# Optimization experiments

Measured on AMD Instinct MI355X. Metric: run time of the kernel, lower is better.

The kernel has to match this reference:

```python
"""Hybrid YOCO-style decoder trunk: multi-scale pooling layers followed by
sliding-window GQA layers with attention sinks that share one K/V.

Inputs:
  x          (BATCH, SEQ, D_MODEL) float32 residual stream
  positions  (BATCH, SEQ) int32 token positions (used for rotary)
  parameters as built in setup_inputs()
Output:
  (BATCH, SEQ, D_MODEL) residual stream after DEPTH layers

Layers 0..N_A-1 : x += PostNorm(PoolMixer(PreNorm(x)));  x += PostNorm(ConvGLU(PreNorm(x)))
Shared K/V      : computed once from the stream after layer N_A-1 (incl. its FFN)
Layers N_A..    : x += PostNorm(SWA_sinks(Wq PreNorm(x), shared K, V));  x += PostNorm(ConvGLU(PreNorm(x)))
"""
import math
import jax, jax.numpy as jnp
from jax import lax

D_MODEL = 1024
BATCH = 8
SEQ = 4096
DEPTH = 4

N_A = DEPTH // 2
N_B = DEPTH - N_A
POOL_WINDOWS = (2, 4, 8, 16)
N_POOL_GROUPS = len(POOL_WINDOWS)
GROUP_CH = D_MODEL // N_POOL_GROUPS
HEAD_DIM = 64
N_Q_HEADS = D_MODEL // HEAD_DIM
N_KV_HEADS = 4
Q_PER_KV = N_Q_HEADS // N_KV_HEADS
WINDOW = 128
BLOCK = 128
ROPE_THETA = 10000.0
ATTN_SCALE = 1.0 / math.sqrt(HEAD_DIM)
NEG_INF = -1e30
D_FF = 2816
CONV_WIDTH = 3
RMS_EPS = 1e-6


def rms_norm(x, g):
    xf = x.astype(jnp.float32)
    y = xf * lax.rsqrt(jnp.mean(xf * xf, axis=-1, keepdims=True) + RMS_EPS)
    return (y * g.astype(jnp.float32)).astype(x.dtype)


def pool_mixer(h, w_pool, scale):
    """Per channel group: causal trailing mean over window w (count excludes padding) minus token,
    then per-group linear map and per-channel scale. h: (B,S,D)."""
    B, S, D = h.shape
    hf = h.astype(jnp.float32)
    csum = jnp.concatenate([jnp.zeros((B, 1, D), jnp.float32), jnp.cumsum(hf, axis=1)], axis=1)
    t = jnp.arange(1, S + 1)
    diffs = []
    for gi, w in enumerate(POOL_WINDOWS):
        sl = slice(gi * GROUP_CH, (gi + 1) * GROUP_CH)
        lo = jnp.maximum(t - w, 0)
        cnt = jnp.minimum(t, w).astype(jnp.float32)
        mean = (csum[:, 1:, sl] - csum[:, lo, sl]) / cnt[None, :, None]
        diffs.append(mean - hf[..., sl])
    d = jnp.stack(diffs, axis=2).astype(h.dtype)
    y = jnp.einsum('bsgc,gcd->bsgd', d, w_pool).reshape(B, S, D)
    return y * scale


def conv_glu_ffn(h, w_in, conv_w, conv_b, w_out):
    """Up-projection -> causal depthwise conv (width 3) -> GeGLU -> down-projection."""
    S = h.shape[1]
    u = h @ w_in
    up = jnp.pad(u, ((0, 0), (CONV_WIDTH - 1, 0), (0, 0)))
    u = sum(conv_w[k] * up[:, k:k + S] for k in range(CONV_WIDTH)) + conv_b
    gate, val = jnp.split(u, 2, axis=-1)
    return (jax.nn.gelu(gate, approximate=True) * val) @ w_out


def rope(x, cos, sin):
    """x: (B,S,H,Dh); cos/sin: (B,S,1,Dh/2). Half-split rotation over the full head dim."""
    xf = x.astype(jnp.float32)
    x1, x2 = jnp.split(xf, 2, axis=-1)
    return jnp.concatenate([x1 * cos - x2 * sin, x2 * cos + x1 * sin], axis=-1).astype(x.dtype)


def rope_tables(positions):
    inv_freq = 1.0 / (ROPE_THETA ** (jnp.arange(0, HEAD_DIM, 2, dtype=jnp.float32) / HEAD_DIM))
    ang = positions.astype(jnp.float32)[..., None] * inv_freq
    return jnp.cos(ang)[:, :, None, :], jnp.sin(ang)[:, :, None, :]


def band_blocks(t):
    """(B,S,Hkv,Dh) -> (B,nb,2*BLOCK,Hkv,Dh): previous block concatenated with own block."""
    B, S = t.shape[:2]
    nb = S // BLOCK
    tb = t.reshape(B, nb, BLOCK, N_KV_HEADS, HEAD_DIM)
    prev = jnp.pad(tb, ((0, 0), (1, 0), (0, 0), (0, 0), (0, 0)))[:, :-1]
    return jnp.concatenate([prev, tb], axis=2).astype(jnp.float32)


def swa_sink_attention(q, kk, vv, sinks):
    """q: (B,S,Hq,Dh) rotated; kk/vv: banded shared keys/values (B,nb,2*BLOCK,Hkv,Dh);
    sinks: (Hq,) per-head sink logits. Causal window of WINDOW keys (t-WINDOW < s <= t)."""
    B, S = q.shape[:2]
    nb = S // BLOCK
    qb = q.reshape(B, nb, BLOCK, N_KV_HEADS, Q_PER_KV, HEAD_DIM).astype(jnp.float32) * ATTN_SCALE
    s = jnp.einsum('bnqhgd,bnkhd->bnhgqk', qb, kk)
    qi = jnp.arange(BLOCK)[:, None]
    kj = jnp.arange(2 * BLOCK)[None, :]
    rel = BLOCK + qi - kj
    blk = jnp.arange(nb)[:, None, None]
    valid = (rel >= 0) & (rel < WINDOW) & (blk * BLOCK + kj - BLOCK >= 0)
    s = jnp.where(valid[None, :, None, None], s, NEG_INF)
    sink = sinks.astype(jnp.float32).reshape(N_KV_HEADS, Q_PER_KV)[None, None, :, :, None, None]
    m = jnp.maximum(jnp.max(s, axis=-1, keepdims=True), sink)
    p = jnp.exp(s - m)
    denom = jnp.sum(p, axis=-1) + jnp.exp(sink - m)[..., 0]
    o = jnp.einsum('bnhgqk,bnkhd->bnhgqd', p, vv) / denom[..., None]
    o = o.transpose(0, 1, 4, 2, 3, 5).reshape(B, S, N_Q_HEADS * HEAD_DIM)
    return o.astype(q.dtype)


def setup_inputs(seed: int = 0) -> dict:
    key = jax.random.key(seed)
    ks = jax.random.split(key, 20)
    f32 = jnp.float32
    D, F = D_MODEL, D_FF
    HQD, HKVD = N_Q_HEADS * HEAD_DIM, N_KV_HEADS * HEAD_DIM

    def gain(k, shape):
        return 1.0 + 0.05 * jax.random.normal(k, shape, f32)

    x = jax.random.normal(ks[0], (BATCH, SEQ, D), f32)
    positions = jnp.broadcast_to(jnp.arange(SEQ, dtype=jnp.int32)[None, :], (BATCH, SEQ))
    return {
        "x": x,
        "positions": positions,
        "mix_pre_g": gain(ks[1], (DEPTH, D)),
        "mix_post_g": gain(ks[2], (DEPTH, D)),
        "pool_w": jax.random.normal(ks[3], (N_A, N_POOL_GROUPS, GROUP_CH, GROUP_CH), f32) * GROUP_CH ** -0.5,
        "pool_scale": 1.0 + 0.1 * jax.random.normal(ks[4], (N_A, D), f32),
        "kv_norm_g": gain(ks[5], (D,)),
        "w_kv": jax.random.normal(ks[6], (D, 2 * HKVD), f32) * D ** -0.5,
        "w_q": jax.random.normal(ks[7], (N_B, D, HQD), f32) * D ** -0.5,
        "w_o": jax.random.normal(ks[8], (N_B, HQD, D), f32) * HQD ** -0.5,
        "sinks": jax.random.normal(ks[9], (N_B, N_Q_HEADS), f32),
        "ffn_pre_g": gain(ks[10], (DEPTH, D)),
        "ffn_post_g": gain(ks[11], (DEPTH, D)),
        "ffn_w_in": jax.random.normal(ks[12], (DEPTH, D, 2 * F), f32) * D ** -0.5,
        "ffn_conv_w": jax.random.normal(ks[13], (DEPTH, CONV_WIDTH, 2 * F), f32) * CONV_WIDTH ** -0.5,
        "ffn_conv_b": 0.01 * jax.random.normal(ks[14], (DEPTH, 2 * F), f32),
        "ffn_w_out": jax.random.normal(ks[15], (DEPTH, F, D), f32) * F ** -0.5,
    }


def reference(x, positions, mix_pre_g, mix_post_g, pool_w, pool_scale, kv_norm_g, w_kv,
              w_q, w_o, sinks, ffn_pre_g, ffn_post_g, ffn_w_in, ffn_conv_w, ffn_conv_b, ffn_w_out):
    B, S, D = x.shape
    cos, sin = rope_tables(positions)
    kk = vv = None
    for layer in range(DEPTH):
        h = rms_norm(x, mix_pre_g[layer])
        if layer < N_A:
            m = pool_mixer(h, pool_w[layer], pool_scale[layer])
        else:
            if layer == N_A:
                hkv = rms_norm(x, kv_norm_g)
                kv = (hkv @ w_kv).reshape(B, S, 2, N_KV_HEADS, HEAD_DIM)
                k_shared = rope(kv[:, :, 0], cos, sin)
                kk, vv = band_blocks(k_shared), band_blocks(kv[:, :, 1])
            j = layer - N_A
            q = rope((h @ w_q[j]).reshape(B, S, N_Q_HEADS, HEAD_DIM), cos, sin)
            m = swa_sink_attention(q, kk, vv, sinks[j]) @ w_o[j]
        x = x + rms_norm(m, mix_post_g[layer])
        f = conv_glu_ffn(rms_norm(x, ffn_pre_g[layer]), ffn_w_in[layer], ffn_conv_w[layer],
                         ffn_conv_b[layer], ffn_w_out[layer])
        x = x + rms_norm(f, ffn_post_g[layer])
    return x
```

## Files before the change

kernel.hip:

```cpp
#include <hip/hip_runtime.h>
#include <hip/hip_cooperative_groups.h>
#include <cstdio>
#include <cstdint>
#include <cmath>
namespace cg = cooperative_groups;

#define LAS __attribute__((address_space(3)))
#define PG8_LAS LAS
typedef unsigned short bf16_t;
typedef short bf16x8 __attribute__((ext_vector_type(8)));
typedef float f32x4 __attribute__((ext_vector_type(4)));
typedef float f32x16 __attribute__((ext_vector_type(16)));
typedef unsigned u32x4 __attribute__((ext_vector_type(4)));
typedef unsigned u32x2 __attribute__((ext_vector_type(2)));
typedef float f32x2_t __attribute__((ext_vector_type(2)));
typedef __bf16 bf16x2_t __attribute__((ext_vector_type(2)));

constexpr int D = 1024, BATCH = 8, SEQ = 4096, M = BATCH * SEQ, DEPTH = 4, NA = 2, FF = 2816, FF2 = 5632;
constexpr int HD = 64, NQH = 16, NKVH = 4, NQKV = 1536;
constexpr float RMS_EPS = 1e-6f;
constexpr float LOG2E = 1.4426950408889634f;

__device__ __forceinline__ unsigned pk2(float lo, float hi) { f32x2_t v = {lo, hi}; bf16x2_t b = __builtin_convertvector(v, bf16x2_t); return __builtin_bit_cast(unsigned, b); }
typedef _Float16 h16x2 __attribute__((ext_vector_type(2)));
// ... 1 lines not shown
__device__ __forceinline__ float h_lo(unsigned u) { return (float)__builtin_bit_cast(h16x2, u).x; }
__device__ __forceinline__ float h_hi(unsigned u) { return (float)__builtin_bit_cast(h16x2, u).y; }
__device__ __forceinline__ float bf_lo(unsigned u) { return __builtin_bit_cast(float, u << 16); }
__device__ __forceinline__ float bf_hi(unsigned u) { return __builtin_bit_cast(float, u & 0xffff0000u); }
template <int CTRL> __device__ __forceinline__ float dppf(float old, float src) {
    return __builtin_bit_cast(float, __builtin_amdgcn_update_dpp(__builtin_bit_cast(int, old), __builtin_bit_cast(int, src), CTRL, 0xf, 0xf, false));
}
constexpr int DPP_SHR1 = 0x111, DPP_SHR2 = 0x112, DPP_ROR1 = 0x121, DPP_ROR2 = 0x122;
__device__ __forceinline__ float gelu_tanh(float x) {
    const float c1 = -2.0f * 0.7978845608028654f * LOG2E, c2 = c1 * 0.044715f;
    const float t = x * (c1 + c2 * x * x);
    const float e = __builtin_amdgcn_exp2f(t);
    return x * __builtin_amdgcn_rcpf(1.0f + e);
}

namespace pg8 {
constexpr int BM = 256, BK = 64, HALF = 128, HTB = HALF * BK * 2  , STAGE_BYTES = 8 * HTB, NXCD = 8, WGM = 8;
__host__ __device__ __forceinline__ int lds_byte(int r, int c) { const int st = (r >> 4) * 2 + (c >> 5), rr = r & 15, cc = c & 31, ob = rr * 64 + cc * 2; return st * 1024 + (ob ^ (((ob >> 9) & 1) << 5)); }
__host__ __device__ __forceinline__ void stage_rc(int b, int& R, int& C) { const int st = b / 1024, sb = b % 1024, swz = sb ^ (((sb >> 9) & 1) << 5); R = (st >> 1) * 16 + swz / 64; C = (st & 1) * 32 + (swz % 64) / 2; }
__host__ __device__ __forceinline__ int perm32(int rho) { const int n = rho >> 4, i = rho & 15; return 8 * (i >> 2) + 4 * n + (i & 3); }

struct Unit { int pm, pn; };
struct Gemm { const bf16_t* A; const bf16_t* Bt; int lda, ldb, K, acol; };

struct StaticOrder {
    int nM, nN, nwg, G, c;
    __host__ __device__ void init(int M_, int N_, int G_, int c_) { nM = M_ / BM; nN = N_ / BM; nwg = nM * nN; G = G_; c = c_; }
    __host__ __device__ bool next(int i, Unit& u) const {
        const long L = (long)i * G + c; if (L >= nwg) return false;
        int wgid = (int)L; { const int q = nwg / NXCD, r = nwg % NXCD, xcd = wgid % NXCD, off = wgid / NXCD; wgid = (xcd < r ? xcd * (q + 1) : r * (q + 1) + (xcd - r) * q) + off; }
// ... 38 lines not shown
            }
            __builtin_amdgcn_fence(__ATOMIC_ACQUIRE, "agent");
        }
        asm volatile("s_waitcnt vmcnt(0) lgkmcnt(0)" ::: "memory"); __builtin_amdgcn_s_barrier(); asm volatile("" ::: "memory");
        if (lane < 32) {
            const float* slot = xbuf + (size_t)(u.pm * BM + row) * 4; float q = 0.f;
#pragma unroll
            for (int t = 0; t < 4; ++t) q += __hip_atomic_load(slot + t, __ATOMIC_RELAXED, __HIP_MEMORY_SCOPE_AGENT);
            S[row] = 1.0f / sqrtf(q * (1.0f / 1024.0f) + RMS_EPS);
        }
        asm volatile("s_waitcnt lgkmcnt(0)" ::: "memory"); __builtin_amdgcn_s_barrier(); asm volatile("" ::: "memory");
    }
};
struct EpiResNorm {
    static constexpr bool PERM = false, AFTER_DRAIN = false, APERM = false;
    const void* xsrc; void* xdst; int src16, dst16; bf16_t* xn; const float* g; RowStats st1, st2;
    __device__ __forceinline__ void operator()(f32x4 (&acc)[2][2][4][2], const Unit& u, int wr, int wc, int fr_in, int fq_in, LAS unsigned char* xl) const {
        unsigned ones = ~0u; asm volatile("" : "+s"(ones));
        int lane = __builtin_amdgcn_mbcnt_hi(ones, __builtin_amdgcn_mbcnt_lo(ones, 0u)); asm volatile("" : "+v"(lane));
        const int fr = lane & 15, fq = lane >> 4; (void)fr_in; (void)fq_in;
        const int wid = wr * 4 + wc;
        const LAS float* S = (const LAS float*)(xl + 4096);
        const int col0 = u.pn * BM + wc * 32 + 4 * fq;
        u32x4 pre[2][2][2][2];
#define RN_LOAD(slot, ai_, mh) do { _Pragma("unroll") for (int mm = 0; mm < 2; ++mm) { const size_t off_ = (size_t)(u.pm * BM + (ai_) * HALF + wr * 64 + ((mh) * 2 + mm) * 16 + fr) * D + col0; \
            _Pragma("unroll") for (int bj = 0; bj < 2; ++bj) _Pragma("unroll") for (int n = 0; n < 2; ++n) { \
                if (src16) { const u32x2 h_ = *(const u32x2*)((const unsigned short*)xsrc + off_ + bj * HALF + n * 16); pre[slot][mm][bj][n] = (u32x4){h_.x, h_.y, 0u, 0u}; } \
                else pre[slot][mm][bj][n] = *(const u32x4*)((const float*)xsrc + off_ + bj * HALF + n * 16); } } } while (0)
#define RN_APPLY(slot, ai_, mh) do { _Pragma("unroll") for (int mm = 0; mm < 2; ++mm) { const int m_ = (mh) * 2 + mm; const int r_ = (ai_) * HALF + wr * 64 + m_ * 16 + fr; const float sr_ = S[r_]; \
            const size_t off_ = (size_t)(u.pm * BM + r_) * D + col0; \
            _Pragma("unroll") for (int bj = 0; bj < 2; ++bj) _Pragma("unroll") for (int n = 0; n < 2; ++n) { const u32x4 p_ = pre[slot][mm][bj][n]; \
                const f32x4 xs_ = src16 ? (f32x4){h_lo(p_.x), h_hi(p_.x), h_lo(p_.y), h_hi(p_.y)} : __builtin_bit_cast(f32x4, p_); \
                const f32x4 x1_ = xs_ + acc[ai_][bj][m_][n] * sr_ * *(const f32x4*)(g + col0 + bj * HALF + n * 16); acc[ai_][bj][m_][n] = x1_; \
                if (dst16) { u32x2 w_; w_.x = pkh2(x1_[0], x1_[1]); w_.y = pkh2(x1_[2], x1_[3]); *(u32x2*)((unsigned short*)xdst + off_ + bj * HALF + n * 16) = w_; } \
                else *(f32x4*)((float*)xdst + off_ + bj * HALF + n * 16) = x1_; } \
            asm volatile("" : "+v"(acc[ai_][0][m_][0]), "+v"(acc[ai_][0][m_][1]), "+v"(acc[ai_][1][m_][0]), "+v"(acc[ai_][1][m_][1])); } } while (0)
        RN_LOAD(0, 0, 0);
        st1.run(acc, u, wr, wc, fr, fq, xl, wid, lane);
        {
            RN_LOAD(1, 0, 1);
            RN_APPLY(0, 0, 0); asm volatile("" ::: "memory");
            RN_LOAD(0, 1, 0);
            RN_APPLY(1, 0, 1); asm volatile("" ::: "memory");
            RN_LOAD(1, 1, 1);
            RN_APPLY(0, 1, 0); asm volatile("" ::: "memory");
            RN_APPLY(1, 1, 1); asm volatile("" ::: "memory");
        }
#undef RN_LOAD
#undef RN_APPLY
        if (xn) {
            st2.run(acc, u, wr, wc, fr, fq, xl, wid, lane);
#pragma unroll
            for (int ai = 0; ai < 2; ++ai)
#pragma unroll
                for (int m = 0; m < 4; ++m) { const int r = ai * HALF + wr * 64 + m * 16 + fr; const float sr = S[r]; const size_t off = (size_t)(u.pm * BM + r) * D + col0;
#pragma unroll
                    for (int bj = 0; bj < 2; ++bj)
#pragma unroll
                        for (int n = 0; n < 2; ++n) { const f32x4 x1 = acc[ai][bj][m][n]; u32x2 w; w.x = pk2(x1[0] * sr, x1[1] * sr); w.y = pk2(x1[2] * sr, x1[3] * sr); *(u32x2*)(xn + off + bj * HALF + n * 16) = w; } }
        }
    }
};

struct EpiQKV {
    static constexpr bool PERM = true, AFTER_DRAIN = false, APERM = false;
    bf16_t* Q; bf16_t* Kb; bf16_t* Vt; const float* cs; const float* sn;
    __device__ __forceinline__ void operator()(f32x4 (&acc)[2][2][4][2], const Unit& u, int wr, int wc, int fr, int fq, LAS unsigned char*) const {
        if (u.pn <= 4) {
            bf16_t* base; int ld, head;
            if (u.pn < 4) { base = Q; ld = D; head = u.pn * 4 + wc; } else { base = Kb; ld = 256; head = wc; }
#pragma unroll
            for (int ai = 0; ai < 2; ++ai)
#pragma unroll
                for (int m = 0; m < 4; ++m) {
                    const int row = u.pm * BM + ai * HALF + wr * 64 + m * 16 + fr;
                    const float* cp = cs + (size_t)row * 32 + 8 * fq; const float* sp = sn + (size_t)row * 32 + 8 * fq;
                    u32x4 w1, w2;
#pragma unroll
                    for (int n = 0; n < 2; ++n) {
                        const f32x4 c = *(const f32x4*)(cp + 4 * n), s = *(const f32x4*)(sp + 4 * n);
                        const f32x4 x1 = acc[ai][0][m][n], x2 = acc[ai][1][m][n];
                        const f32x4 o1 = x1 * c - x2 * s, o2 = x2 * c + x1 * s;
// ... 15 lines not shown
                    for (int bj = 0; bj < 2; ++bj)
#pragma unroll
                        for (int n = 0; n < 2; ++n)
#pragma unroll
                            for (int e = 0; e < 4; ++e) {
                                const int c = bj * HALF + wc * 32 + 8 * fq + 4 * n + e, hk = c >> 6, d = c & 63;
                                Vt[((size_t)((b * NKVH + hk) * HD + d)) * SEQ + s] = (bf16_t)(pk2(acc[ai][bj][m][n][e], 0.f) & 0xffffu);
                            }
                }
        }
    }
};

struct EpiGlu {
    static constexpr bool PERM = true, AFTER_DRAIN = false, APERM = true;
    bf16_t* Aout; const float* cw; const float* cb; float* side;
    __device__ __forceinline__ void operator()(f32x4 (&acc)[2][2][4][2], const Unit& u, int wr, int wc, int fr, int fq, LAS unsigned char* xl) const {
        LAS f32x4* X = (LAS f32x4*)xl;
        const int tc0 = wc * 32 + 8 * fq;
        f32x4 W[2][8];
#define GLU_LOADW(n) do { const int c0 = u.pn * 128 + tc0 + 4 * (n); \
            W[n][0] = *(const f32x4*)(cw + c0); W[n][1] = *(const f32x4*)(cw + FF2 + c0); W[n][2] = *(const f32x4*)(cw + 2 * FF2 + c0); W[n][3] = *(const f32x4*)(cb + c0); \
            W[n][4] = *(const f32x4*)(cw + FF + c0); W[n][5] = *(const f32x4*)(cw + FF2 + FF + c0); W[n][6] = *(const f32x4*)(cw + 2 * FF2 + FF + c0); W[n][7] = *(const f32x4*)(cb + FF + c0); } while (0)
        GLU_LOADW(0);
        if (fr == 15) {
#pragma unroll
            for (int ai = 0; ai < 2; ++ai)
#pragma unroll
                for (int bj = 0; bj < 2; ++bj)
#pragma unroll
                    for (int n = 0; n < 2; ++n) { X[((ai * 2 + wr) * 2 + 0) * 64 + ((bj * HALF + tc0 + 4 * n) >> 2)] = acc[ai][bj][2][n]; X[((ai * 2 + wr) * 2 + 1) * 64 + ((bj * HALF + tc0 + 4 * n) >> 2)] = acc[ai][bj][3][n]; }
        }
        if (wr == 0 && fr == 0) {
#pragma unroll
            for (int bj = 0; bj < 2; ++bj)
#pragma unroll
                for (int n = 0; n < 2; ++n) { *(f32x4*)(side + ((size_t)(u.pm * 4 + 0)) * FF2 + u.pn * 256 + bj * HALF + tc0 + 4 * n) = acc[0][bj][0][n]; *(f32x4*)(side + ((size_t)(u.pm * 4 + 1)) * FF2 + u.pn * 256 + bj * HALF + tc0 + 4 * n) = acc[0][bj][1][n]; }
        }
        if (wr == 1 && fr == 15) {
// ... 202 lines not shown
}

__device__ __forceinline__ void transpose_item(const float* W, int ldw, int k0, int n0, bf16_t* WT, int ldo, int orow0, const float* gk, const float* gn, float cst, LAS float* scr, int lane) {
#pragma unroll 8
    for (int i = 0; i < 32; ++i) { const int kk = 2 * i + (lane >> 5); float v = W[(size_t)(k0 + kk) * ldw + n0 + (lane & 31)]; if (gk) v *= gk[k0 + kk]; scr[kk * 33 + (lane & 31)] = v; }
    asm volatile("s_waitcnt lgkmcnt(0)" ::: "memory");
    const int c = lane & 7;
#pragma unroll
    for (int j = 0; j < 4; ++j) { const int n = (lane >> 3) + 8 * j; const LAS float* s = scr + (8 * c) * 33 + n;
        const float gg = (gn ? gn[n0 + n] : 1.0f) * cst;
        u32x4 o; o.x = pk2(s[0 * 33] * gg, s[1 * 33] * gg); o.y = pk2(s[2 * 33] * gg, s[3 * 33] * gg); o.z = pk2(s[4 * 33] * gg, s[5 * 33] * gg); o.w = pk2(s[6 * 33] * gg, s[7 * 33] * gg);
        *(u32x4*)(WT + (size_t)(orow0 + n) * ldo + k0 + 8 * c) = o; }
    asm volatile("s_waitcnt lgkmcnt(0)" ::: "memory");
}

__device__ __forceinline__ void row_phase(const float* xsrc, const bf16_t* t, const float* g, float* xdst, bf16_t* xn, int gw, int NGW, int lane) {
    f32x4 gv[4];
#pragma unroll
    for (int j = 0; j < 4; ++j) gv[j] = g ? *(const f32x4*)(g + 4 * lane + 256 * j) : (f32x4){0.f, 0.f, 0.f, 0.f};
    f32x4 xv[4], xnx[4]; u32x2 tw[4], tnx[4];
    if (gw < M) {
#pragma unroll
        for (int j = 0; j < 4; ++j) { xv[j] = *(const f32x4*)(xsrc + (size_t)gw * D + 4 * lane + 256 * j); tw[j] = t ? *(const u32x2*)(t + (size_t)gw * D + 4 * lane + 256 * j) : (u32x2){0u, 0u}; }
    }
    for (int m = gw; m < M; m += NGW) {
        const int mn = m + NGW;
        if (mn < M) {
#pragma unroll
            for (int j = 0; j < 4; ++j) { xnx[j] = *(const f32x4*)(xsrc + (size_t)mn * D + 4 * lane + 256 * j); tnx[j] = t ? *(const u32x2*)(t + (size_t)mn * D + 4 * lane + 256 * j) : (u32x2){0u, 0u}; }
        }
        if (t) {
// ... 1 lines not shown
#pragma unroll
            for (int j = 0; j < 4; ++j) { const u32x2 w = tw[j];
                tv[j] = (f32x4){bf_lo(w.x), bf_hi(w.x), bf_lo(w.y), bf_hi(w.y)}; ss += (tv[j][0] * tv[j][0] + tv[j][1] * tv[j][1]) + (tv[j][2] * tv[j][2] + tv[j][3] * tv[j][3]); }
            const float rs = 1.0f / sqrtf(wave_sum(ss) * (1.0f / D) + RMS_EPS);
#pragma unroll
            for (int j = 0; j < 4; ++j) xv[j] += tv[j] * rs * gv[j];
        }
        if (xdst) {
#pragma unroll
            for (int j = 0; j < 4; ++j) *(f32x4*)(xdst + (size_t)m * D + 4 * lane + 256 * j) = xv[j];
        }
        if (xn) {
            float s2 = 0.f;
#pragma unroll
            for (int j = 0; j < 4; ++j) s2 += (xv[j][0] * xv[j][0] + xv[j][1] * xv[j][1]) + (xv[j][2] * xv[j][2] + xv[j][3] * xv[j][3]);
            const float r2 = 1.0f / sqrtf(wave_sum(s2) * (1.0f / D) + RMS_EPS);
#pragma unroll
            for (int j = 0; j < 4; ++j) { u32x2 w; w.x = pk2(xv[j][0] * r2, xv[j][1] * r2); w.y = pk2(xv[j][2] * r2, xv[j][3] * r2); *(u32x2*)(xn + (size_t)m * D + 4 * lane + 256 * j) = w; }
        }
#pragma unroll
        for (int j = 0; j < 4; ++j) { xv[j] = xnx[j]; tw[j] = tnx[j]; }
    }
}

__device__ __forceinline__ void add8(float (&a)[8], const u32x4 v, float sgn) {
    a[0] += sgn * bf_lo(v.x); a[1] += sgn * bf_hi(v.x); a[2] += sgn * bf_lo(v.y); a[3] += sgn * bf_hi(v.y); a[4] += sgn * bf_lo(v.z); a[5] += sgn * bf_hi(v.z); a[6] += sgn * bf_lo(v.w); a[7] += sgn * bf_hi(v.w);
}
__device__ __forceinline__ void diff_phase(const bf16_t* xn, bf16_t* dd, int gtid, int NT) {
    for (int item = gtid; item < (M / 32) * 128; item += NT) {
        const int c = item & 127, t0 = (item >> 7) * 32, ts0 = t0 & (SEQ - 1), grp = c >> 5, w = 2 << grp;
        const bf16_t* base = xn + (size_t)t0 * D + 8 * c;
        float S[8] = {0.f, 0.f, 0.f, 0.f, 0.f, 0.f, 0.f, 0.f};
#pragma unroll
        for (int k = 1; k < 16; ++k) { if (k < w && ts0 - k >= 0) add8(S, *(const u32x4*)(base - (size_t)k * D), 1.0f); }
#pragma unroll 1
        for (int i0 = 0; i0 < 32; i0 += 8) {
            u32x4 cur[8], old[8];
#pragma unroll
            for (int i = 0; i < 8; ++i) { cur[i] = *(const u32x4*)(base + (size_t)(i0 + i) * D);
                old[i] = (i0 + i > 0 && ts0 + i0 + i - w >= 0) ? *(const u32x4*)(base + (size_t)(i0 + i - w) * D) : (u32x4){0u, 0u, 0u, 0u}; }
#pragma unroll
            for (int i = 0; i < 8; ++i) {
                if (i0 + i > 0) add8(S, old[i], -1.0f);
                add8(S, cur[i], 1.0f);
                const int ts = ts0 + i0 + i; const float ic = 1.0f / (float)((ts + 1) < w ? (ts + 1) : w);
                const u32x4 v = cur[i];
                u32x4 o; o.x = pk2(S[0] * ic - bf_lo(v.x), S[1] * ic - bf_hi(v.x)); o.y = pk2(S[2] * ic - bf_lo(v.y), S[3] * ic - bf_hi(v.y));
                o.z = pk2(S[4] * ic - bf_lo(v.z), S[5] * ic - bf_hi(v.z)); o.w = pk2(S[6] * ic - bf_lo(v.w), S[7] * ic - bf_hi(v.w));
                *(u32x4*)(dd + (size_t)(t0 + i0 + i) * D + 8 * c) = o;
            }
        }
    }
}

__device__ __forceinline__ void fixup_phase(const float* side, const float* cw, const float* cb, bf16_t* Aout, int gtid, int NT) {
    for (int idx = gtid; idx < 128 * 2 * (FF / 4); idx += NT) {
        const int c = 4 * (idx % (FF / 4)), i = (idx / (FF / 4)) & 1, pm = idx / (2 * (FF / 4));
        const int sc = (c >> 7) * 256 + (c & 127);
        const f32x4 z = (f32x4){0.f, 0.f, 0.f, 0.f};
        const bool first = (pm & 15) == 0;
        const float* sp = side + (size_t)pm * 4 * FF2 + sc; const float* pp = sp - 4 * FF2;
        f32x4 o;
        {
// ... 172 lines not shown
    }
    __syncthreads();
}

enum { T_PRO = 0, T_ROWA, T_DIFF, T_POOLG, T_ROWB, T_QKV, T_ATTN, T_WO, T_GLU, T_FIX, T_DOWN };
constexpr int NPH = 23;
__host__ __device__ __forceinline__ void decode_phase(int ph, int& type, int& layer) {
    if (ph == 0) { type = T_PRO; layer = 0; return; }
    if (ph <= 10) { const int k = (ph - 1) % 5; layer = (ph - 1) / 5; type = (int)((0xA9832ull >> (4 * k)) & 15); return; }
    const int k = (ph - 11) % 6; layer = 2 + (ph - 11) / 6; type = (int)((0xA98765ull >> (4 * k)) & 15);
}
#ifndef PH_MASK
#define PH_MASK 0xFFFF
#endif
#define PH_ON(t) (((PH_MASK) >> (t)) & 1)
template <bool COOP>
__global__ void __launch_bounds__(NWAVES * 64, 2) yoco_fwd(Args a) {
    extern __shared__ __attribute__((aligned(16))) unsigned char lds_raw[];
    LAS unsigned char* lds = (LAS unsigned char*)lds_raw;
    const int G = gridDim.x, blk = blockIdx.x;
    const int wave_s = __builtin_amdgcn_readfirstlane(threadIdx.x >> 6);
    volatile LAS unsigned* MISC = (volatile LAS unsigned*)(lds + pg8::STAGE_BYTES + 8192);
    if (threadIdx.x < 16) MISC[threadIdx.x] = 0u;
    __syncthreads();
    XcdBarrier xbar; xbar.bar = (unsigned*)(a.ws + WS_CTL); xbar.x = 0; xbar.st = nullptr;
    if constexpr (COOP) xbar = xcd_barrier_post((unsigned*)(a.ws + WS_CTL), MISC + 8);
    int ph0 = a.ph_lo;
    if (PH_ON(T_PRO) && ph0 == 0) {
        int lane = __builtin_amdgcn_mbcnt_hi(~0u, __builtin_amdgcn_mbcnt_lo(~0u, 0u)); asm volatile("" : "+v"(lane));
        const int wave = wave_s, tid = wave * 64 + lane;
// ... 28 lines not shown
                { const int lg = r / I_P; r %= I_P; const int l = lg >> 2, grp = lg & 3, kb = r / 8, nbk = r % 8;
                    transpose_item(a.pool_w + (size_t)lg * 256 * 256, 256, kb * 64, nbk * 32, BTP + (size_t)l * D * 256, 256, grp * 256 + nbk * 32, a.mix_pre_g + l * D + grp * 256, a.pool_scale + l * D + grp * 256, 1.0f, scr, lane); }
            }
            for (int idx = blk * (NWAVES * 64) + tid; idx < M * 32; idx += G * NWAVES * 64) {
                const int row = idx >> 5, i = idx & 31;
                const float ang = (float)a.positions[row] * a.inv_freq[i];
                const double ad = (double)ang; const double kq = rint(ad * 0.63661977236758134308); const double rr = ad - kq * 1.57079632679489661923;
                const double r2 = rr * rr;
                const double sv = rr * (1.0 + r2 * (-1.0 / 6 + r2 * (1.0 / 120 + r2 * (-1.0 / 5040 + r2 * (1.0 / 362880 + r2 * (-1.0 / 39916800 + r2 * (1.0 / 6227020800.0)))))));
                const double cv = 1.0 + r2 * (-0.5 + r2 * (1.0 / 24 + r2 * (-1.0 / 720 + r2 * (1.0 / 40320 + r2 * (-1.0 / 3628800 + r2 * (1.0 / 479001600.0 + r2 * (-1.0 / 87178291200.0)))))));
                const int qd = ((int)kq) & 3;
                const double c = (qd == 0) ? cv : (qd == 1) ? -sv : (qd == 2) ? -cv : sv;
                const double s = (qd == 0) ? sv : (qd == 1) ? cv : (qd == 2) ? -sv : -cv;
                COSB[idx] = (float)c; SINB[idx] = (float)s;
            }
            row_phase(a.x, nullptr, nullptr, nullptr, XN, gw, NGW, lane);
        }
        ph0 = 1;
        if (ph0 < a.ph_hi) { if constexpr (COOP) { cg::this_grid().sync(); } }
    }
    int rep = 0; (void)rep;
    for (int ph = ph0 < 1 ? 1 : ph0; ph < a.ph_hi; ++ph) {
        int type, layer; decode_phase(ph, type, layer);
        unsigned ones = ~0u; asm volatile("" : "+s"(ones));
        int lane = __builtin_amdgcn_mbcnt_hi(ones, __builtin_amdgcn_mbcnt_lo(ones, 0u)); asm volatile("" : "+v"(lane));
        const int wave = wave_s, tid = wave * 64 + lane;
        const int gw = blk * NWAVES + wave, NGW = G * NWAVES;
        unsigned char* ws = a.ws; asm volatile("" : "+s"(ws));
        bf16_t* BT1 = (bf16_t*)(ws + WS_BT1); bf16_t* BT2 = (bf16_t*)(ws + WS_BT2); bf16_t* BTQKV = (bf16_t*)(ws + WS_BTQKV); bf16_t* BTO = (bf16_t*)(ws + WS_BTO); bf16_t* BTP = (bf16_t*)(ws + WS_BTP);
        float* COSB = (float*)(ws + WS_COS); float* SINB = (float*)(ws + WS_SIN); float* SIDE = (float*)(ws + WS_SIDE);
        bf16_t* XN = (bf16_t*)(ws + WS_XN); bf16_t* TB = (bf16_t*)(ws + WS_T); bf16_t* KB = (bf16_t*)(ws + WS_K); bf16_t* VT = (bf16_t*)(ws + WS_VT);
        bf16_t* AB = (bf16_t*)(ws + WS_A); bf16_t* DB = AB; bf16_t* QO = AB; bf16_t* OB = AB + (size_t)M * D;
        if (false) {
        } else if (PH_ON(T_DIFF) && type == T_DIFF) {
            diff_phase(XN, DB, blk * (NWAVES * 64) + tid, G * NWAVES * 64);
        } else if (PH_ON(T_FIX) && type == T_FIX) {
            fixup_phase(SIDE, a.ffn_conv_w + (size_t)layer * 3 * FF2, a.ffn_conv_b + (size_t)layer * FF2, AB, blk * (NWAVES * 64) + tid, G * NWAVES * 64);
        } else if (PH_ON(T_ATTN) && type == T_ATTN) {
            attn_phase(lds, QO, KB, VT, OB, a.sinks + (layer - 2) * NQH, blk, G, wave, lane, tid);
        } else if (PH_ON(T_GLU) && type == T_GLU) {
            pg8::Gemm g{XN, BT1 + (size_t)layer * FF2 * D, D, D, D, 0}; pg8::StaticOrder S; S.init(M, FF2, G, blk);
            pg8::EpiGlu E{AB, a.ffn_conv_w + (size_t)layer * 3 * FF2, a.ffn_conv_b + (size_t)layer * FF2, SIDE};
            pg8::gemm_phase<pg8::EpiGlu, pg8::StaticOrder, true, true>(lds, g, S, E, tid);
        } else if (PH_ON(T_QKV) && type == T_QKV) {
            pg8::Gemm g{XN, BTQKV + (size_t)(layer - 2) * NQKV * D, D, D, D, 0}; pg8::StaticOrder S; S.init(M, layer == 2 ? NQKV : D, G, blk);
            pg8::EpiQKV E{QO, KB, VT, COSB, SINB};
            pg8::gemm_phase<pg8::EpiQKV, pg8::StaticOrder, true, true>(lds, g, S, E, tid);
        } else if (PH_ON(T_DOWN)) {
            pg8::Gemm g; const float* gain; const void* xs = (const void*)(ws + WS_XH); void* xd = (void*)(ws + WS_XH); int s16 = 1, d16 = 1; bf16_t* xno = XN;
            if (type == T_POOLG) { g = pg8::Gemm{DB, BTP + (size_t)layer * D * 256, D, 256, 256, 256}; gain = a.mix_post_g + layer * D; if (layer == 0) { xs = (const void*)a.x; s16 = 0; } }
            else if (type == T_WO) { g = pg8::Gemm{OB, BTO + (size_t)(layer - 2) * D * D, D, D, D, 0}; gain = a.mix_post_g + layer * D; }
            else { g = pg8::Gemm{AB, BT2 + (size_t)layer * D * FF, FF, FF, FF, 0}; gain = a.ffn_post_g + layer * D; if (layer == DEPTH - 1) { xno = nullptr; xd = (void*)a.out; d16 = 0; } }
            pg8::StaticOrder S; S.init(M, D, G, blk);
            unsigned* ctl = (unsigned*)(ws + WS_CTL);
            int bank = 2 * ph;
#if defined(PROBE_DUP)
            if ((((PROBE_DUP) >> type) & 1) && rep == 0) { gain = (const float*)(ws + WS_CTL + 3584 * 1024); bank += 46; }
#endif
            pg8::RowStats st1{(float*)(ws + WS_T), ctl + CW_SEAM + bank * 8192}, st2{(float*)(ws + WS_T) + (size_t)M * 4, ctl + CW_SEAM + (bank + 1) * 8192};
            pg8::EpiResNorm E{xs, xd, s16, d16, xno, gain, st1, st2};
            pg8::gemm_phase<pg8::EpiResNorm, pg8::StaticOrder, true, true>(lds, g, S, E, tid);
        }
        if (ph + 1 < a.ph_hi) {
            if constexpr (COOP) { xcd_barrier(xbar); }
        }
#if defined(PROBE_DUP)
        if ((((PROBE_DUP) >> type) & 1) && rep == 0) { rep = 1; --ph; } else rep = 0;
#endif
    }
}

extern "C" void kernel_launch(void* const* d_in, const int* in_sizes, int n_in, void* d_out, int out_size, void* d_ws, size_t ws_size, hipStream_t stream) {
    static int grid = 0;
    static float invf[32];
    if (grid == 0) {
// ... 34 lines not shown
```

Before: 3.401 ms.

## Defer pre-norm row scaling into consumer epilogues and drop cross-tile stats wait

The residual epilogue no longer waits for the second cross-tile RMS statistic before writing the normalized bf16 input. It writes the unscaled residual in bf16 and stores per-tile partial sums of squares into slots. Each consumer applies the per-row rsqrt scale later: the GLU and QKV GEMM epilogues read it from a small LDS table built at phase start, and the pooling diff phase rescales every tap. The initial row phase also writes an fp16 copy of x so the first residual epilogue always reads 16-bit input. This removes a grid-level spin-wait and synchronisation per residual phase, at the cost of extra per-row scale work in consumers and the precision change of quantising unnormalized values to bf16.

```diff
diff --git a/kernel.hip b/kernel.hip
--- a/kernel.hip
+++ b/kernel.hip
@@ -39,6 +39,10 @@
     return x * __builtin_amdgcn_rcpf(1.0f + e);
 }
 
+__device__ __forceinline__ float rs_from_slots(const float* slots, int row) {
+    const f32x4 v = *(const f32x4*)(slots + (size_t)row * 4);
+    return 1.0f / sqrtf(((v[0] + v[1]) + (v[2] + v[3])) * (1.0f / 1024.0f) + RMS_EPS);
+}
 namespace pg8 {
 constexpr int BM = 256, BK = 64, HALF = 128, HTB = HALF * BK * 2  , STAGE_BYTES = 8 * HTB, NXCD = 8, WGM = 8;
 __host__ __device__ __forceinline__ int lds_byte(int r, int c) { const int st = (r >> 4) * 2 + (c >> 5), rr = r & 15, cc = c & 31, ob = rr * 64 + cc * 2; return st * 1024 + (ob ^ (((ob >> 9) & 1) << 5)); }
@@ -107,7 +111,24 @@
 };
 struct EpiResNorm {
     static constexpr bool PERM = false, AFTER_DRAIN = false, APERM = false;
-    const void* xsrc; void* xdst; int src16, dst16; bf16_t* xn; const float* g; RowStats st1, st2;
+    static __device__ __forceinline__ void partial(const f32x4 (&v)[2][2][4][2], const Unit& u, int wr, int wc, int fr, int fq, LAS unsigned char* xl, int wid, int lane, float* slots) {
+        LAS float* P = (LAS float*)xl;
+#pragma unroll
+        for (int ai = 0; ai < 2; ++ai)
+#pragma unroll
+            for (int m = 0; m < 4; ++m) {
+                float q = 0.f;
+#pragma unroll
+                for (int bj = 0; bj < 2; ++bj)
+#pragma unroll
+                    for (int n = 0; n < 2; ++n) { const f32x4 d = v[ai][bj][m][n]; q += (d[0] * d[0] + d[1] * d[1]) + (d[2] * d[2] + d[3] * d[3]); }
+                q += __shfl_xor(q, 16); q += __shfl_xor(q, 32);
+                if (fq == 0) P[(ai * HALF + wr * 64 + m * 16 + fr) * 4 + wc] = q;
+            }
+        asm volatile("s_waitcnt lgkmcnt(0)" ::: "memory"); __builtin_amdgcn_s_barrier(); asm volatile("" ::: "memory");
+        if (lane < 32) { const int row = wid * 32 + lane; slots[(size_t)(u.pm * BM + row) * 4 + u.pn] = (P[row * 4 + 0] + P[row * 4 + 1]) + (P[row * 4 + 2] + P[row * 4 + 3]); }
+    }
+    const unsigned short* xsrc; void* xdst; int dst16; bf16_t* xn; const float* g; RowStats st1, st2;
     __device__ __forceinline__ void operator()(f32x4 (&acc)[2][2][4][2], const Unit& u, int wr, int wc, int fr_in, int fq_in, LAS unsigned char* xl) const {
         unsigned ones = ~0u; asm volatile("" : "+s"(ones));
         int lane = __builtin_amdgcn_mbcnt_hi(ones, __builtin_amdgcn_mbcnt_lo(ones, 0u)); asm volatile("" : "+v"(lane));
@@ -115,50 +136,54 @@
         const int wid = wr * 4 + wc;
         const LAS float* S = (const LAS float*)(xl + 4096);
         const int col0 = u.pn * BM + wc * 32 + 4 * fq;
-        u32x4 pre[2][2][2][2];
-#define RN_LOAD(slot, ai_, mh) do { _Pragma("unroll") for (int mm = 0; mm < 2; ++mm) { const size_t off_ = (size_t)(u.pm * BM + (ai_) * HALF + wr * 64 + ((mh) * 2 + mm) * 16 + fr) * D + col0; \
-            _Pragma("unroll") for (int bj = 0; bj < 2; ++bj) _Pragma("unroll") for (int n = 0; n < 2; ++n) { \
-                if (src16) { const u32x2 h_ = *(const u32x2*)((const unsigned short*)xsrc + off_ + bj * HALF + n * 16); pre[slot][mm][bj][n] = (u32x4){h_.x, h_.y, 0u, 0u}; } \
-                else pre[slot][mm][bj][n] = *(const u32x4*)((const float*)xsrc + off_ + bj * HALF + n * 16); } } } while (0)
-#define RN_APPLY(slot, ai_, mh) do { _Pragma("unroll") for (int mm = 0; mm < 2; ++mm) { const int m_ = (mh) * 2 + mm; const int r_ = (ai_) * HALF + wr * 64 + m_ * 16 + fr; const float sr_ = S[r_]; \
-            const size_t off_ = (size_t)(u.pm * BM + r_) * D + col0; \
-            _Pragma("unroll") for (int bj = 0; bj < 2; ++bj) _Pragma("unroll") for (int n = 0; n < 2; ++n) { const u32x4 p_ = pre[slot][mm][bj][n]; \
-                const f32x4 xs_ = src16 ? (f32x4){h_lo(p_.x), h_hi(p_.x), h_lo(p_.y), h_hi(p_.y)} : __builtin_bit_cast(f32x4, p_); \
-                const f32x4 x1_ = xs_ + acc[ai_][bj][m_][n] * sr_ * *(const f32x4*)(g + col0 + bj * HALF + n * 16); acc[ai_][bj][m_][n] = x1_; \
-                if (dst16) { u32x2 w_; w_.x = pkh2(x1_[0], x1_[1]); w_.y = pkh2(x1_[2], x1_[3]); *(u32x2*)((unsigned short*)xdst + off_ + bj * HALF + n * 16) = w_; } \
-                else *(f32x4*)((float*)xdst + off_ + bj * HALF + n * 16) = x1_; } \
-            asm volatile("" : "+v"(acc[ai_][0][m_][0]), "+v"(acc[ai_][0][m_][1]), "+v"(acc[ai_][1][m_][0]), "+v"(acc[ai_][1][m_][1])); } } while (0)
-        RN_LOAD(0, 0, 0);
+        u32x2 pre[2][4][2][2]; f32x4 gv[2][2];
+#define RN_LD(ai, m) do { const unsigned off_ = (unsigned)(u.pm * BM + (ai) * HALF + wr * 64 + (m) * 16 + fr) * D + col0; \
+            _Pragma("unroll") for (int bj = 0; bj < 2; ++bj) _Pragma("unroll") for (int n = 0; n < 2; ++n) pre[ai][m][bj][n] = *(const u32x2*)(xsrc + off_ + bj * HALF + n * 16); } while (0)
+        RN_LD(0, 0); RN_LD(0, 1); RN_LD(0, 2); RN_LD(0, 3); RN_LD(1, 0); RN_LD(1, 1); RN_LD(1, 2); RN_LD(1, 3);
+#undef RN_LD
+#pragma unroll
+        for (int bj = 0; bj < 2; ++bj)
+#pragma unroll
+            for (int n = 0; n < 2; ++n) gv[bj][n] = *(const f32x4*)(g + col0 + bj * HALF + n * 16);
         st1.run(acc, u, wr, wc, fr, fq, xl, wid, lane);
-        {
-            RN_LOAD(1, 0, 1);
-            RN_APPLY(0, 0, 0); asm volatile("" ::: "memory");
-            RN_LOAD(0, 1, 0);
-            RN_APPLY(1, 0, 1); asm volatile("" ::: "memory");
-            RN_LOAD(1, 1, 1);
-            RN_APPLY(0, 1, 0); asm volatile("" ::: "memory");
-            RN_APPLY(1, 1, 1); asm volatile("" ::: "memory");
-        }
-#undef RN_LOAD
-#undef RN_APPLY
+#pragma unroll
+        for (int ai = 0; ai < 2; ++ai)
+#pragma unroll
+            for (int m = 0; m < 4; ++m) { const int r = ai * HALF + wr * 64 + m * 16 + fr; const float sr = S[r]; const unsigned off = (unsigned)(u.pm * BM + r) * D + col0;
+#pragma unroll
+                for (int bj = 0; bj < 2; ++bj)
+#pragma unroll
+                    for (int n = 0; n < 2; ++n) { const u32x2 p = pre[ai][m][bj][n];
+                        const f32x4 x1 = (f32x4){h_lo(p.x), h_hi(p.x), h_lo(p.y), h_hi(p.y)} + acc[ai][bj][m][n] * sr * gv[bj][n]; acc[ai][bj][m][n] = x1;
+                        if (dst16) { u32x2 w; w.x = pkh2(x1[0], x1[1]); w.y = pkh2(x1[2], x1[3]); *(u32x2*)((unsigned short*)xdst + off + bj * HALF + n * 16) = w; }
+                        else *(f32x4*)((float*)xdst + off + bj * HALF + n * 16) = x1; }
+                asm volatile("" : "+v"(acc[ai][0][m][0]), "+v"(acc[ai][0][m][1]), "+v"(acc[ai][1][m][0]), "+v"(acc[ai][1][m][1])); }
         if (xn) {
-            st2.run(acc, u, wr, wc, fr, fq, xl, wid, lane);
 #pragma unroll
             for (int ai = 0; ai < 2; ++ai)
 #pragma unroll
-                for (int m = 0; m < 4; ++m) { const int r = ai * HALF + wr * 64 + m * 16 + fr; const float sr = S[r]; const size_t off = (size_t)(u.pm * BM + r) * D + col0;
+                for (int m = 0; m < 4; ++m) { const int r = ai * HALF + wr * 64 + m * 16 + fr; const unsigned off = (unsigned)(u.pm * BM + r) * D + col0;
 #pragma unroll
                     for (int bj = 0; bj < 2; ++bj)
 #pragma unroll
-                        for (int n = 0; n < 2; ++n) { const f32x4 x1 = acc[ai][bj][m][n]; u32x2 w; w.x = pk2(x1[0] * sr, x1[1] * sr); w.y = pk2(x1[2] * sr, x1[3] * sr); *(u32x2*)(xn + off + bj * HALF + n * 16) = w; } }
+                        for (int n = 0; n < 2; ++n) { const f32x4 x1 = acc[ai][bj][m][n]; u32x2 w; w.x = pk2(x1[0], x1[1]); w.y = pk2(x1[2], x1[3]); *(u32x2*)(xn + off + bj * HALF + n * 16) = w; } }
+            partial(acc, u, wr, wc, fr, fq, xl, wid, lane, st2.xbuf);
         }
     }
 };
 
 struct EpiQKV {
     static constexpr bool PERM = true, AFTER_DRAIN = false, APERM = false;
-    bf16_t* Q; bf16_t* Kb; bf16_t* Vt; const float* cs; const float* sn;
+    bf16_t* Q; bf16_t* Kb; bf16_t* Vt; const float* cs; const float* sn; const LAS float* rsl; int pm8;
     __device__ __forceinline__ void operator()(f32x4 (&acc)[2][2][4][2], const Unit& u, int wr, int wc, int fr, int fq, LAS unsigned char*) const {
+#pragma unroll
+        for (int ai = 0; ai < 2; ++ai)
+#pragma unroll
+            for (int m = 0; m < 4; ++m) { const float rs = rsl[((u.pm >> 3) - pm8) * 256 + ai * HALF + wr * 64 + m * 16 + fr];
+#pragma unroll
+                for (int bj = 0; bj < 2; ++bj)
+#pragma unroll
+                    for (int n = 0; n < 2; ++n) acc[ai][bj][m][n] = acc[ai][bj][m][n] * rs; }
         if (u.pn <= 4) {
             bf16_t* base; int ld, head;
             if (u.pn < 4) { base = Q; ld = D; head = u.pn * 4 + wc; } else { base = Kb; ld = 256; head = wc; }
@@ -204,7 +229,7 @@
 
 struct EpiGlu {
     static constexpr bool PERM = true, AFTER_DRAIN = false, APERM = true;
-    bf16_t* Aout; const float* cw; const float* cb; float* side;
+    bf16_t* Aout; const float* cw; const float* cb; float* side; const LAS float* rsl; int pm8;
     __device__ __forceinline__ void operator()(f32x4 (&acc)[2][2][4][2], const Unit& u, int wr, int wc, int fr, int fq, LAS unsigned char* xl) const {
         LAS f32x4* X = (LAS f32x4*)xl;
         const int tc0 = wc * 32 + 8 * fq;
@@ -213,6 +238,14 @@
             W[n][0] = *(const f32x4*)(cw + c0); W[n][1] = *(const f32x4*)(cw + FF2 + c0); W[n][2] = *(const f32x4*)(cw + 2 * FF2 + c0); W[n][3] = *(const f32x4*)(cb + c0); \
             W[n][4] = *(const f32x4*)(cw + FF + c0); W[n][5] = *(const f32x4*)(cw + FF2 + FF + c0); W[n][6] = *(const f32x4*)(cw + 2 * FF2 + FF + c0); W[n][7] = *(const f32x4*)(cb + FF + c0); } while (0)
         GLU_LOADW(0);
+#pragma unroll
+        for (int ai = 0; ai < 2; ++ai)
+#pragma unroll
+            for (int m = 0; m < 4; ++m) { const float rs = rsl[((u.pm >> 3) - pm8) * 256 + ai * HALF + wr * 64 + 4 * fr + m];
+#pragma unroll
+                for (int bj = 0; bj < 2; ++bj)
+#pragma unroll
+                    for (int n = 0; n < 2; ++n) acc[ai][bj][m][n] = acc[ai][bj][m][n] * rs; }
         if (fr == 15) {
 #pragma unroll
             for (int ai = 0; ai < 2; ++ai)
@@ -445,7 +478,7 @@
     asm volatile("s_waitcnt lgkmcnt(0)" ::: "memory");
 }
 
-__device__ __forceinline__ void row_phase(const float* xsrc, const bf16_t* t, const float* g, float* xdst, bf16_t* xn, int gw, int NGW, int lane) {
+__device__ __forceinline__ void row_phase(const float* xsrc, const bf16_t* t, const float* g, float* xdst, bf16_t* xn, float* slots, unsigned short* xh, int gw, int NGW, int lane) {
     f32x4 gv[4];
 #pragma unroll
     for (int j = 0; j < 4; ++j) gv[j] = g ? *(const f32x4*)(g + 4 * lane + 256 * j) : (f32x4){0.f, 0.f, 0.f, 0.f};
@@ -477,9 +510,12 @@
             float s2 = 0.f;
 #pragma unroll
             for (int j = 0; j < 4; ++j) s2 += (xv[j][0] * xv[j][0] + xv[j][1] * xv[j][1]) + (xv[j][2] * xv[j][2] + xv[j][3] * xv[j][3]);
-            const float r2 = 1.0f / sqrtf(wave_sum(s2) * (1.0f / D) + RMS_EPS);
-#pragma unroll
-            for (int j = 0; j < 4; ++j) { u32x2 w; w.x = pk2(xv[j][0] * r2, xv[j][1] * r2); w.y = pk2(xv[j][2] * r2, xv[j][3] * r2); *(u32x2*)(xn + (size_t)m * D + 4 * lane + 256 * j) = w; }
+            const float wave_sum_s2 = wave_sum(s2);
+#pragma unroll
+            for (int j = 0; j < 4; ++j) { u32x2 w; w.x = pk2(xv[j][0], xv[j][1]); w.y = pk2(xv[j][2], xv[j][3]); *(u32x2*)(xn + (size_t)m * D + 4 * lane + 256 * j) = w; }
+#pragma unroll
+            for (int j = 0; j < 4; ++j) { u32x2 w; w.x = pkh2(xv[j][0], xv[j][1]); w.y = pkh2(xv[j][2], xv[j][3]); *(u32x2*)(xh + (size_t)m * D + 4 * lane + 256 * j) = w; }
+            if (lane == 0) *(f32x4*)(slots + (size_t)m * 4) = (f32x4){wave_sum_s2, 0.f, 0.f, 0.f};
         }
 #pragma unroll
         for (int j = 0; j < 4; ++j) { xv[j] = xnx[j]; tw[j] = tnx[j]; }
@@ -489,13 +525,13 @@
 __device__ __forceinline__ void add8(float (&a)[8], const u32x4 v, float sgn) {
     a[0] += sgn * bf_lo(v.x); a[1] += sgn * bf_hi(v.x); a[2] += sgn * bf_lo(v.y); a[3] += sgn * bf_hi(v.y); a[4] += sgn * bf_lo(v.z); a[5] += sgn * bf_hi(v.z); a[6] += sgn * bf_lo(v.w); a[7] += sgn * bf_hi(v.w);
 }
-__device__ __forceinline__ void diff_phase(const bf16_t* xn, bf16_t* dd, int gtid, int NT) {
+__device__ __forceinline__ void diff_phase(const bf16_t* xn, const float* slots, bf16_t* dd, int gtid, int NT) {
     for (int item = gtid; item < (M / 32) * 128; item += NT) {
         const int c = item & 127, t0 = (item >> 7) * 32, ts0 = t0 & (SEQ - 1), grp = c >> 5, w = 2 << grp;
         const bf16_t* base = xn + (size_t)t0 * D + 8 * c;
         float S[8] = {0.f, 0.f, 0.f, 0.f, 0.f, 0.f, 0.f, 0.f};
 #pragma unroll
-        for (int k = 1; k < 16; ++k) { if (k < w && ts0 - k >= 0) add8(S, *(const u32x4*)(base - (size_t)k * D), 1.0f); }
+        for (int k = 1; k < 16; ++k) { if (k < w && ts0 - k >= 0) add8(S, *(const u32x4*)(base - (size_t)k * D), rs_from_slots(slots, t0 - k)); }
 #pragma unroll 1
         for (int i0 = 0; i0 < 32; i0 += 8) {
             u32x4 cur[8], old[8];
@@ -504,12 +540,14 @@
                 old[i] = (i0 + i > 0 && ts0 + i0 + i - w >= 0) ? *(const u32x4*)(base + (size_t)(i0 + i - w) * D) : (u32x4){0u, 0u, 0u, 0u}; }
 #pragma unroll
             for (int i = 0; i < 8; ++i) {
-                if (i0 + i > 0) add8(S, old[i], -1.0f);
-                add8(S, cur[i], 1.0f);
-                const int ts = ts0 + i0 + i; const float ic = 1.0f / (float)((ts + 1) < w ? (ts + 1) : w);
+                const int ts = ts0 + i0 + i;
+                if (i0 + i > 0 && ts - w >= 0) add8(S, old[i], -rs_from_slots(slots, t0 + i0 + i - w));
+                const float rc = rs_from_slots(slots, t0 + i0 + i);
+                add8(S, cur[i], rc);
+                const float ic = 1.0f / (float)((ts + 1) < w ? (ts + 1) : w);
                 const u32x4 v = cur[i];
-                u32x4 o; o.x = pk2(S[0] * ic - bf_lo(v.x), S[1] * ic - bf_hi(v.x)); o.y = pk2(S[2] * ic - bf_lo(v.y), S[3] * ic - bf_hi(v.y));
-                o.z = pk2(S[4] * ic - bf_lo(v.z), S[5] * ic - bf_hi(v.z)); o.w = pk2(S[6] * ic - bf_lo(v.w), S[7] * ic - bf_hi(v.w));
+                u32x4 o; o.x = pk2(S[0] * ic - rc * bf_lo(v.x), S[1] * ic - rc * bf_hi(v.x)); o.y = pk2(S[2] * ic - rc * bf_lo(v.y), S[3] * ic - rc * bf_hi(v.y));
+                o.z = pk2(S[4] * ic - rc * bf_lo(v.z), S[5] * ic - rc * bf_hi(v.z)); o.w = pk2(S[6] * ic - rc * bf_lo(v.w), S[7] * ic - rc * bf_hi(v.w));
                 *(u32x4*)(dd + (size_t)(t0 + i0 + i) * D + 8 * c) = o;
             }
         }
@@ -712,6 +750,10 @@
 #define PH_MASK 0xFFFF
 #endif
 #define PH_ON(t) (((PH_MASK) >> (t)) & 1)
+#define RS_TABLE() LAS float* rsl = (LAS float*)(lds + pg8::STAGE_BYTES + 8192 + 256); int pm8 = 0; \
+    { pg8::Unit u0; if (S.next(0, u0)) { pm8 = u0.pm >> 3; const float* sl_ = (const float*)(ws + WS_T) + (size_t)M * 4; \
+        for (int e_ = tid; e_ < 768; e_ += NWAVES * 64) { const int pmv = u0.pm + 8 * (e_ >> 8); if (pmv < M / 256) rsl[e_] = rs_from_slots(sl_, pmv * 256 + (e_ & 255)); } } \
+      __syncthreads(); }
 template <bool COOP>
 __global__ void __launch_bounds__(NWAVES * 64, 2) yoco_fwd(Args a) {
     extern __shared__ __attribute__((aligned(16))) unsigned char lds_raw[];
@@ -770,7 +812,7 @@
                 const double s = (qd == 0) ? sv : (qd == 1) ? cv : (qd == 2) ? -sv : -cv;
                 COSB[idx] = (float)c; SINB[idx] = (float)s;
             }
-            row_phase(a.x, nullptr, nullptr, nullptr, XN, gw, NGW, lane);
+            row_phase(a.x, nullptr, nullptr, nullptr, XN, (float*)(ws + WS_T) + (size_t)M * 4, (unsigned short*)(ws + WS_XH), gw, NGW, lane);
         }
         ph0 = 1;
         if (ph0 < a.ph_hi) { if constexpr (COOP) { cg::this_grid().sync(); } }
@@ -789,22 +831,24 @@
         bf16_t* AB = (bf16_t*)(ws + WS_A); bf16_t* DB = AB; bf16_t* QO = AB; bf16_t* OB = AB + (size_t)M * D;
         if (false) {
         } else if (PH_ON(T_DIFF) && type == T_DIFF) {
-            diff_phase(XN, DB, blk * (NWAVES * 64) + tid, G * NWAVES * 64);
+            diff_phase(XN, (const float*)(ws + WS_T) + (size_t)M * 4, DB, blk * (NWAVES * 64) + tid, G * NWAVES * 64);
         } else if (PH_ON(T_FIX) && type == T_FIX) {
             fixup_phase(SIDE, a.ffn_conv_w + (size_t)layer * 3 * FF2, a.ffn_conv_b + (size_t)layer * FF2, AB, blk * (NWAVES * 64) + tid, G * NWAVES * 64);
         } else if (PH_ON(T_ATTN) && type == T_ATTN) {
             attn_phase(lds, QO, KB, VT, OB, a.sinks + (layer - 2) * NQH, blk, G, wave, lane, tid);
         } else if (PH_ON(T_GLU) && type == T_GLU) {
             pg8::Gemm g{XN, BT1 + (size_t)layer * FF2 * D, D, D, D, 0}; pg8::StaticOrder S; S.init(M, FF2, G, blk);
-            pg8::EpiGlu E{AB, a.ffn_conv_w + (size_t)layer * 3 * FF2, a.ffn_conv_b + (size_t)layer * FF2, SIDE};
+            RS_TABLE();
+            pg8::EpiGlu E{AB, a.ffn_conv_w + (size_t)layer * 3 * FF2, a.ffn_conv_b + (size_t)layer * FF2, SIDE, rsl, pm8};
             pg8::gemm_phase<pg8::EpiGlu, pg8::StaticOrder, true, true>(lds, g, S, E, tid);
         } else if (PH_ON(T_QKV) && type == T_QKV) {
             pg8::Gemm g{XN, BTQKV + (size_t)(layer - 2) * NQKV * D, D, D, D, 0}; pg8::StaticOrder S; S.init(M, layer == 2 ? NQKV : D, G, blk);
-            pg8::EpiQKV E{QO, KB, VT, COSB, SINB};
+            RS_TABLE();
+            pg8::EpiQKV E{QO, KB, VT, COSB, SINB, rsl, pm8};
             pg8::gemm_phase<pg8::EpiQKV, pg8::StaticOrder, true, true>(lds, g, S, E, tid);
         } else if (PH_ON(T_DOWN)) {
-            pg8::Gemm g; const float* gain; const void* xs = (const void*)(ws + WS_XH); void* xd = (void*)(ws + WS_XH); int s16 = 1, d16 = 1; bf16_t* xno = XN;
-            if (type == T_POOLG) { g = pg8::Gemm{DB, BTP + (size_t)layer * D * 256, D, 256, 256, 256}; gain = a.mix_post_g + layer * D; if (layer == 0) { xs = (const void*)a.x; s16 = 0; } }
+            pg8::Gemm g; const float* gain; void* xd = (void*)(ws + WS_XH); int d16 = 1; bf16_t* xno = XN;
+            if (type == T_POOLG) { g = pg8::Gemm{DB, BTP + (size_t)layer * D * 256, D, 256, 256, 256}; gain = a.mix_post_g + layer * D; }
             else if (type == T_WO) { g = pg8::Gemm{OB, BTO + (size_t)(layer - 2) * D * D, D, D, D, 0}; gain = a.mix_post_g + layer * D; }
             else { g = pg8::Gemm{AB, BT2 + (size_t)layer * D * FF, FF, FF, FF, 0}; gain = a.ffn_post_g + layer * D; if (layer == DEPTH - 1) { xno = nullptr; xd = (void*)a.out; d16 = 0; } }
             pg8::StaticOrder S; S.init(M, D, G, blk);
@@ -814,7 +858,7 @@
             if ((((PROBE_DUP) >> type) & 1) && rep == 0) { gain = (const float*)(ws + WS_CTL + 3584 * 1024); bank += 46; }
 #endif
             pg8::RowStats st1{(float*)(ws + WS_T), ctl + CW_SEAM + bank * 8192}, st2{(float*)(ws + WS_T) + (size_t)M * 4, ctl + CW_SEAM + (bank + 1) * 8192};
-            pg8::EpiResNorm E{xs, xd, s16, d16, xno, gain, st1, st2};
+            pg8::EpiResNorm E{(const unsigned short*)(ws + WS_XH), xd, d16, xno, gain, st1, st2};
             pg8::gemm_phase<pg8::EpiResNorm, pg8::StaticOrder, true, true>(lds, g, S, E, tid);
         }
         if (ph + 1 < a.ph_hi) {
```

Result: no change. 3.351 ms (-1.5%).
